# Kernel optimization log

Measured on AMD Instinct MI355X. Metric: run time of the kernel, lower is better.

## Reference

```python
import math
import jax, jax.numpy as jnp
from jax import lax
import numpy as np

D_MODEL = 1024
BATCH = 16
SEQ = 4096
DEPTH = 2
DEC_BATCH = 2
DEC_SEQ = 8192

HEAD_DIM = 64
N_BRANCHES = 4
BRANCH_WIDTH = D_MODEL // 4
RET_HEADS = BRANCH_WIDTH // HEAD_DIM
RET_CHUNK = 128
ROPE_BASE = 10000.0
CONV_CH = BRANCH_WIDTH
CONV_WIDTH = 31
GRID_W = 64
NA_HEADS = BRANCH_WIDTH // HEAD_DIM
NA_WIN_ROWS = 8
NA_WIN_COLS = 16
NA_QBLK_COLS = 16
NA_KBLK_COLS = NA_QBLK_COLS + NA_WIN_COLS
SWA_Q_HEADS = BRANCH_WIDTH // HEAD_DIM
SWA_KV_HEADS = SWA_Q_HEADS // 2
SWA_WINDOW = 128
SWA_BLOCK = 128
T5_BUCKETS = 32
T5_MAX_DIST = 128
D_FF = 4 * D_MODEL
NORM_EPS = 1e-6
NEG_INF = -1e30
IN_SIZES = (BRANCH_WIDTH, BRANCH_WIDTH, BRANCH_WIDTH, BRANCH_WIDTH,
            CONV_CH, CONV_CH,
            BRANCH_WIDTH, BRANCH_WIDTH, BRANCH_WIDTH,
            BRANCH_WIDTH, SWA_KV_HEADS * HEAD_DIM, SWA_KV_HEADS * HEAD_DIM)
IN_COLS = sum(IN_SIZES)


def rmsnorm(x, gain):
    xf = x.astype(jnp.float32)
    y = xf * lax.rsqrt(jnp.mean(xf * xf, axis=-1, keepdims=True) + NORM_EPS)
    return (y * gain.astype(jnp.float32)).astype(x.dtype)


def layernorm(x, gain, bias):
    xf = x.astype(jnp.float32)
    mu = jnp.mean(xf, axis=-1, keepdims=True)
    var = jnp.mean(jnp.square(xf - mu), axis=-1, keepdims=True)
    y = (xf - mu) * lax.rsqrt(var + NORM_EPS)
    return (y * gain.astype(jnp.float32) + bias.astype(jnp.float32)).astype(x.dtype)


def rotary(x, pos):
    half = x.shape[-1] // 2
    inv = ROPE_BASE ** (-np.arange(half, dtype=np.float32) / half)
    ang = pos[:, None] * inv[None, :]
    cos = jnp.cos(ang)[None, :, None, :].astype(x.dtype)
    sin = jnp.sin(ang)[None, :, None, :].astype(x.dtype)
    x1, x2 = x[..., :half], x[..., half:]
    return jnp.concatenate([x1 * cos - x2 * sin, x1 * sin + x2 * cos], axis=-1)


def retention_scan(q, k, v, log_g, include_diag):
    B, T, H, dk = q.shape
    dv = v.shape[-1]
    C = RET_CHUNK
    N = T // C

    def chunks(t):
        return t.reshape(B, N, C, H, t.shape[-1]).transpose(0, 3, 1, 2, 4)

    qc, kc, vc = chunks(q), chunks(k), chunks(v)
    pos = np.arange(C, dtype=np.float32)
    diff = pos[:, None] - pos[None, :]
    mask = (diff >= 0) if include_diag else (diff > 0)
    decay = jnp.exp(jnp.where(mask, diff[None] * log_g[:, None, None], -jnp.inf)).astype(q.dtype)
    scores = jnp.einsum('bhncd,bhnmd->bhncm', qc, kc) * decay[:, None]
    o_intra = jnp.einsum('bhncm,bhnme->bhnce', scores, vc)
    zeta = jnp.exp((C - 1 - pos)[None, :] * log_g[:, None]).astype(q.dtype)[:, None, :, None]
    xi = jnp.exp((pos + 1)[None, :] * log_g[:, None]).astype(q.dtype)[:, None, :, None]
    chunk_state = jnp.einsum('bhnmd,bhnme->nbhde', kc * zeta, vc)
    g_chunk = jnp.exp(C * log_g).astype(q.dtype)[None, :, None, None]

    def step(R, u):
        return g_chunk * R + u, R

    _, R_prev = lax.scan(step, jnp.zeros((B, H, dk, dv), q.dtype), chunk_state)
    o_inter = jnp.einsum('bhncd,nbhde->bhnce', qc * xi, R_prev)
    return (o_intra + o_inter).transpose(0, 2, 3, 1, 4).reshape(B, T, H, dv)


def retention_branch(q, k, v, g, decay_logit, gn_gain):
    B, T, _ = q.shape
    pos = jnp.arange(T, dtype=jnp.float32)
    q = rotary(q.reshape(B, T, RET_HEADS, HEAD_DIM), pos) * (HEAD_DIM ** -0.5)
    k = rotary(k.reshape(B, T, RET_HEADS, HEAD_DIM), pos)
    v = v.reshape(B, T, RET_HEADS, HEAD_DIM)
    log_g = jax.nn.log_sigmoid(decay_logit.astype(jnp.float32))
    fwd = retention_scan(q, k, v, log_g[0], True)
    bwd = retention_scan(q[:, ::-1], k[:, ::-1], v[:, ::-1], log_g[1], False)[:, ::-1]
    of = (fwd + bwd).astype(jnp.float32)
    mu = jnp.mean(of, axis=-1, keepdims=True)
    var = jnp.mean(jnp.square(of - mu), axis=-1, keepdims=True)
    o = ((of - mu) * lax.rsqrt(var + NORM_EPS)).reshape(B, T, BRANCH_WIDTH) * gn_gain.astype(jnp.float32)
    return o.astype(g.dtype) * jax.nn.silu(g)


def conv_branch(a, b, dw_kernel, dw_bias, ln_gain, ln_bias):
    u = a * jax.nn.sigmoid(b)
    y = lax.conv_general_dilated(u, dw_kernel[:, None, :], window_strides=(1,),
                                 padding=[(CONV_WIDTH // 2, CONV_WIDTH // 2)],
                                 dimension_numbers=('NWC', 'WIO', 'NWC'),
                                 feature_group_count=CONV_CH) + dw_bias
    return jax.nn.silu(layernorm(y, ln_gain, ln_bias))


def neighborhood_attention(q, k, v, rpb):
    B, T, H, d = q.shape
    rows = T // GRID_W
    wr = min(NA_WIN_ROWS, rows)
    nblk = GRID_W // NA_QBLK_COLS
    qcol = np.arange(GRID_W).reshape(nblk, NA_QBLK_COLS)
    win_start = np.clip(qcol - NA_WIN_COLS // 2, 0, GRID_W - NA_WIN_COLS)
    kblk_start = np.minimum(win_start[:, 0], GRID_W - NA_KBLK_COLS)
    kcol = kblk_start[:, None] + np.arange(NA_KBLK_COLS)
    rel = kcol[:, None, :] - win_start[:, :, None]
    col_mask = (rel >= 0) & (rel < NA_WIN_COLS)
    dc_idx = np.clip(kcol[:, None, :] - qcol[:, :, None] + NA_WIN_COLS - 1, 0, 2 * NA_WIN_COLS - 2)
    kg = k.reshape(B, rows, GRID_W, H, d)[:, :, kcol]
    vg = v.reshape(B, rows, GRID_W, H, d)[:, :, kcol]
    qg = q.reshape(B, rows, nblk, NA_QBLK_COLS, H, d).transpose(1, 0, 2, 3, 4, 5)
    rpb32 = rpb.astype(jnp.float32)
    scale = d ** -0.5

    def row_block(args):
        r, q_r = args
        start = jnp.clip(r - wr // 2, 0, rows - wr)
        k_r = lax.dynamic_slice_in_dim(kg, start, wr, axis=1)
        v_r = lax.dynamic_slice_in_dim(vg, start, wr, axis=1)
        s = jnp.einsum('bjqhd,bijkhd->bhjqik', q_r, k_r).astype(jnp.float32) * scale
        dr_idx = start + jnp.arange(wr) - r + NA_WIN_ROWS - 1
        bias = rpb32[:, dr_idx][:, :, dc_idx]
        s = s + bias.transpose(0, 2, 3, 1, 4)[None]
        s = jnp.where(col_mask[:, :, None, :], s, NEG_INF)
        p = jax.nn.softmax(s.reshape(B, H, nblk, NA_QBLK_COLS, wr * NA_KBLK_COLS), axis=-1)
        p = p.reshape(s.shape).astype(v.dtype)
        return jnp.einsum('bhjqik,bijkhd->bjqhd', p, v_r)

    out = lax.map(row_block, (jnp.arange(rows), qg))
    return out.transpose(1, 0, 2, 3, 4, 5).reshape(B, T, H * d)


def t5_bucket(rel):
    half = T5_BUCKETS // 2
    exact = half // 2
    n = np.abs(rel)
    large = exact + (np.log(np.maximum(n, 1) / exact) / math.log(T5_MAX_DIST / exact) * (half - exact)).astype(np.int64)
    large = np.minimum(large, half - 1)
    return (rel > 0).astype(np.int64) * half + np.where(n < exact, n, large)


def sliding_window_attention(q, k, v, t5_bias, sink):
    B, T, Hq, d = q.shape
    Hkv = k.shape[2]
    G = Hq // Hkv
    nb = T // SWA_BLOCK
    KB = 3 * SWA_BLOCK
    qb = q.reshape(B, nb, SWA_BLOCK, Hkv, G, d)

    def band(t):
        tb = t.reshape(B, nb, SWA_BLOCK, Hkv, d)
        tp = jnp.pad(tb, ((0, 0), (1, 1), (0, 0), (0, 0), (0, 0)))
        return jnp.concatenate([tp[:, :-2], tp[:, 1:-1], tp[:, 2:]], axis=2)

    kb, vb = band(k), band(v)
    kpos = np.arange(KB) - SWA_BLOCK
    rel = kpos[None, :] - np.arange(SWA_BLOCK)[:, None]
    abs_kpos = np.arange(nb)[:, None] * SWA_BLOCK + kpos[None, :]
    valid = (np.abs(rel) <= SWA_WINDOW)[None] & ((abs_kpos >= 0) & (abs_kpos < T))[:, None, :]
    bias = t5_bias.astype(jnp.float32)[t5_bucket(rel)]
    bias = bias.transpose(2, 0, 1).reshape(Hkv, G, 1, SWA_BLOCK, KB)
    s = jnp.einsum('bnqhgd,bnshd->bhgnqs', qb, kb).astype(jnp.float32) * (d ** -0.5) + bias
    s = jnp.where(valid, s, NEG_INF)
    sk = sink.astype(jnp.float32).reshape(Hkv, G, 1, 1)
    m = jnp.maximum(jnp.max(s, axis=-1), sk)
    p = jnp.exp(s - m[..., None])
    denom = jnp.sum(p, axis=-1) + jnp.exp(sk - m)
    p = (p / denom[..., None]).astype(v.dtype)
    out = jnp.einsum('bhgnqs,bnshd->bnqhgd', p, vb)
    return out.reshape(B, T, Hq * d)


def mixer(h, w_in, ret_decay_logit, ret_gn_gain, conv_dw_kernel, conv_dw_bias, conv_ln_gain, conv_ln_bias,
          na_rpb, swa_sink, t5_bias, w_branch, w_merge, w_out):
    B, T, _ = h.shape
    split_points = [int(s) for s in np.cumsum(IN_SIZES)[:-1]]
    rq, rk, rv, rg, ca, cb, nq, nk, nv, sq, sk, sv = jnp.split(h @ w_in, split_points, axis=-1)
    ret = retention_branch(rq, rk, rv, rg, ret_decay_logit, ret_gn_gain)
    conv = conv_branch(ca, cb, conv_dw_kernel, conv_dw_bias, conv_ln_gain, conv_ln_bias)
    na = neighborhood_attention(nq.reshape(B, T, NA_HEADS, HEAD_DIM), nk.reshape(B, T, NA_HEADS, HEAD_DIM),
                                nv.reshape(B, T, NA_HEADS, HEAD_DIM), na_rpb)
    swa = sliding_window_attention(sq.reshape(B, T, SWA_Q_HEADS, HEAD_DIM), sk.reshape(B, T, SWA_KV_HEADS, HEAD_DIM),
                                   sv.reshape(B, T, SWA_KV_HEADS, HEAD_DIM), t5_bias, swa_sink)
    branches = (ret, conv, na, swa)
    merged = jax.nn.sigmoid(h @ w_merge[0]) * (branches[0] @ w_branch[0])
    for i in range(1, N_BRANCHES):
        merged = merged + jax.nn.sigmoid(h @ w_merge[i]) * (branches[i] @ w_branch[i])
    return merged @ w_out


def trunk(x, c, w_ada, b_ada, norm_gain, w_in, ret_decay_logit, ret_gn_gain, conv_dw_kernel, conv_dw_bias,
          conv_ln_gain, conv_ln_bias, na_rpb, swa_sink, t5_bias, w_branch, w_merge, w_out, w_ff1, w_ff2, final_gain):
    for l in range(DEPTH):
        mod = jax.nn.silu(c) @ w_ada[l] + b_ada[l]
        sh1, sc1, g1, sh2, sc2, g2 = [m[:, None, :] for m in jnp.split(mod, 6, axis=-1)]
        h = rmsnorm(x, norm_gain[l, 0]) * (1 + sc1) + sh1
        x = x + g1 * mixer(h, w_in[l], ret_decay_logit[l], ret_gn_gain[l], conv_dw_kernel[l], conv_dw_bias[l],
                           conv_ln_gain[l], conv_ln_bias[l], na_rpb[l], swa_sink[l], t5_bias,
                           w_branch[l], w_merge[l], w_out[l])
        h = rmsnorm(x, norm_gain[l, 1]) * (1 + sc2) + sh2
        x = x + g2 * (jnp.square(jax.nn.relu(h @ w_ff1[l])) @ w_ff2[l])
    return rmsnorm(x, final_gain)


def setup_inputs(seed: int = 0) -> dict:
    key = jax.random.key(seed)
    ks = jax.random.split(key, 24)

    def nrm(k, shape, scale):
# ... rest of the reference not shown
```

## Files before the change

kernel.hip:

```cpp
#include <hip/hip_runtime.h>
#include <hip/hip_cooperative_groups.h>
#include <cstdio>
namespace cg = cooperative_groups;

typedef unsigned short u16;
typedef short bf16x8 __attribute__((ext_vector_type(8)));
typedef float f32x4 __attribute__((ext_vector_type(4)));
#define DEVI __device__ __forceinline__

constexpr int M = 81920;
constexpr int MP = 65536;
constexpr int SMEM_BYTES = 131072;
constexpr int NTHR = 512;
constexpr int MH = M;

struct Params {
  const float* in[23];
  float* out;
  unsigned char* ws;
};

constexpr size_t SZ_WIN = 3072ull * 1024, SZ_WMERGE = 4ull * 1024 * 1024, SZ_WBRANCH = 4ull * 1024 * 256,
                 SZ_WOUT = 1024ull * 1024, SZ_WFF = 4096ull * 1024;
constexpr size_t OFF_WIN = 0;
// ... 14 lines not shown
constexpr size_t OFF_RG = OFF_RVT + C256;
constexpr size_t OFF_CA = OFF_RG + C256;
constexpr size_t OFF_CB = OFF_CA + C256;
constexpr size_t OFF_NQ = OFF_CB + C256;
constexpr size_t OFF_NK = OFF_NQ + C256;
constexpr size_t OFF_NVT = OFF_NK + C256;
constexpr size_t OFF_SQ = OFF_NVT + C256;
constexpr size_t OFF_SK = OFF_SQ + C256;
constexpr size_t OFF_SVT = OFF_SK + C128;
constexpr size_t OFF_U = OFF_SVT + C128;
constexpr size_t OFF_R = OFF_U + 2560ull * 2 * 4096 * 4;
constexpr size_t OFF_BR = OFF_R + 2560ull * 2 * 4096 * 2;
constexpr size_t OFF_END = OFF_BR + (size_t)M * 1024 * 2;
constexpr size_t OFF_BAR = OFF_END;
constexpr size_t WS_NEED = OFF_BAR + 1024;
constexpr size_t OFF_MERGED = OFF_H;
constexpr size_t OFF_GATES = OFF_X;
static_assert(OFF_GATES + (size_t)MH * 4096 * 2 <= OFF_END, "gates fit");
constexpr size_t OFF_HID = OFF_X;
static_assert(OFF_HID + (size_t)M * 4096 * 2 <= OFF_END, "hid fits");

DEVI u16 f2bf(float f) {
  unsigned u = __float_as_uint(f);
  u += 0x7fffu + ((u >> 16) & 1u);
  return (u16)(u >> 16);
}
DEVI float bf2f(u16 h) { return __uint_as_float(((unsigned)h) << 16); }
typedef __bf16 bf16x2_t __attribute__((ext_vector_type(2)));
typedef float f32x2_t __attribute__((ext_vector_type(2)));
DEVI unsigned pack2(float a, float b) {
  f32x2_t v = {a, b};
// ... 82 lines not shown
  }
}

#define LAS __attribute__((address_space(3)))
namespace g8 {
constexpr int BM = 256, BK = 64, HALF = 128, HTB = HALF * BK * 2, NXCD = 8, WGM = 8;
DEVI int lds_byte(int r, int c) {
  const int st = (r >> 4) * 2 + (c >> 5), rr = r & 15, cc = c & 31, ob = rr * 64 + cc * 2;
  return st * 1024 + (ob ^ (((ob >> 9) & 1) << 5));
}
DEVI void stage_rc(int b, int& R, int& C) {
  const int st = b / 1024, sb = b % 1024, swz = sb ^ (((sb >> 9) & 1) << 5);
  R = (st >> 1) * 16 + swz / 64;
  C = (st & 1) * 32 + (swz % 64) / 2;
}
struct Unit { int pm, pn, aux; size_t aoff, boff; };
struct Order {
  int nM, nN, nwg, G, c, K;
  DEVI void init(int nM_, int nN_, int G_, int c_, int K_ = 1024) { nM = nM_; nN = nN_; nwg = nM * nN; G = G_; c = c_; K = K_; }
  DEVI bool next(int i, Unit& u) const {
    const long L = (long)i * G + c;
    if (L >= nwg) return false;
    int wgid = (int)L;
    {
      const int q = nwg / NXCD, r = nwg % NXCD, xcd = wgid % NXCD, off = wgid / NXCD;
      wgid = (xcd < r ? xcd * (q + 1) : r * (q + 1) + (xcd - r) * q) + off;
    }
    const int nig = WGM * nN, gid = wgid / nig, fm = gid * WGM, gsz = (nM - fm) < WGM ? (nM - fm) : WGM;
    u.pm = fm + ((wgid % nig) % gsz);
    u.pn = (wgid % nig) / gsz;
    u.aux = 0;
    u.aoff = (size_t)u.pm * 512 * K;
    u.boff = (size_t)u.pn * 512 * K;
    return true;
  }
};

DEVI int perm32(int rho) { const int n = rho >> 4, i = rho & 15; return 8 * (i >> 2) + 4 * n + (i & 3); }
template <bool PERM, class Epi, class Sched>
DEVI void gemm_phase(LAS unsigned char* lds, const u16* gA, const u16* gBt, const int K, const Sched& S, const Epi& E) {
  const int tid = otid(), wid = __builtin_amdgcn_readfirstlane(tid >> 6), lane = tid & 63, wr = wid >> 2, wc = wid & 3,
            fr = lane & 15, fq = lane >> 4;
  const int nt = K / BK;
  unsigned voffA[2], voffB[2];
#pragma unroll
  for (int i = 0; i < 2; ++i) {
    int R, C;
    stage_rc(tid * 16 + i * 8192, R, C);
    voffA[i] = (unsigned)(R * K + C) * 2u;
    const int Rb = PERM ? ((R & ~31) + perm32(R & 31)) : R;
    voffB[i] = (unsigned)(Rb * K + C) * 2u;
  }
  const size_t kstep = (size_t)(BK * 2);
  const size_t hstep = (size_t)HALF * K * 2;
  const unsigned ldsw = (unsigned)wid * 1024u;
  const int aoff = lds_byte(wr * 64 + fr, fq * 8), boff = lds_byte(wc * 32 + fr, fq * 8);
#define G8_SA(b, h) (((b) * 2 + (h)) * HTB)
#define G8_SB(b, h) ((4 + (b) * 2 + (h)) * HTB)
// ... 19 lines not shown
      for (int m = 0; m < 4; ++m)
#pragma unroll
        for (int n = 0; n < 2; ++n) acc[a][b][m][n] = f32x4{0.f, 0.f, 0.f, 0.f};
  bf16x8 At[4][2], B0[2][2], B1[2][2];
  const char* cA = (const char*)gA + cur.aoff;
  const char* cB = (const char*)gBt + cur.boff;
  G8_STAGEV(G8_SB(0, 0), cB, voffB); G8_STAGEV(G8_SA(0, 0), cA, voffA); G8_STAGEV(G8_SB(0, 1), cB + hstep, voffB); G8_STAGEV(G8_SA(0, 1), cA + hstep, voffA);
  if (wr == 1) G8_BAR;
  G8_WAIT_V(4); G8_BAR;
  G8_STAGEV(G8_SB(1, 0), cB + kstep, voffB); G8_STAGEV(G8_SA(1, 0), cA + kstep, voffA); G8_STAGEV(G8_SB(1, 1), cB + hstep + kstep, voffB);
  G8_WAIT_V(6); G8_BAR;
  for (;;) {
    const bool has_next = S.next(ui + 1, nxt);
    const char* nA = has_next ? (const char*)gA + nxt.aoff : cA;
    const char* nB = has_next ? (const char*)gBt + nxt.boff : cB;
    for (int t = 0; t < nt; t += 2) {
      const bool last = (t == nt - 2);
      const char* a1 = cA + (size_t)(t + 1) * kstep;
      const char* a2 = last ? nA : cA + (size_t)(t + 2) * kstep;
      const char* b2 = last ? nB : cB + (size_t)(t + 2) * kstep;
      const char* a3 = a2 + kstep;
      const char* b3 = b2 + kstep;
      G8_LDB(B0, 0, 0); G8_SCHED; G8_LDA(At, 0, 0); G8_STAGEV(G8_SA(1, 1), a1 + hstep, voffA);
      G8_WAIT_L(8); G8_BAR; G8_WAIT_L(0); G8_MMA(0, 0, At, B0); G8_BAR; G8_SCHED;
      G8_LDB(B1, 0, 1); G8_STAGEV(G8_SB(0, 0), b2, voffB);
      G8_BAR; G8_WAIT_L(0); G8_MMA(0, 1, At, B1); G8_BAR;
      G8_LDA(At, 0, 1); G8_STAGEV(G8_SA(0, 0), a2, voffA);
      G8_BAR; G8_WAIT_L(0); G8_MMA(1, 0, At, B0); G8_BAR; G8_SCHED;
      G8_STAGEV(G8_SB(0, 1), b2 + hstep, voffB);
      G8_WAIT_V(6); G8_BAR; G8_MMA(1, 1, At, B1); G8_BAR;
// ... 129 lines not shown
      const int tile = db >> 2, b = db & 3;
      const int base = tile < 2 ? tile * 256 : (tile < 7 ? (tile + 1) * 256 : (tile + 2) * 256);
      srcc = base + b * 64;
      perm = tile < 2;
    } else {
      const int d2 = db - 32, tile = d2 >> 2, b = d2 & 3;
      if (tile == 0) srcc = 512 + b * 64;
      else if (tile == 1) srcc = 2048 + b * 64;
      else if (tile == 2) srcc = 256 + b * 64;
      else srcc = b < 2 ? 2688 + b * 64 : 2560 + (b - 2) * 64;
      perm = false;
    }
  }
};
template <class MapF>
DEVI void xpose_convert(const float* __restrict__ src, int K, int N, int NB, u16* __restrict__ dst, int rot, float* smf, MapF map) {
  const int tid = otid();
  const int ntile = (K >> 6) * NB;
  const int G = gridDim.x;
  int start = (int)obid() - (rot % G);
  if (start < 0) start += G;
  for (int t = start; t < ntile; t += G) {
    const int k0 = (t / NB) << 6, db = t % NB;
    int srcc; bool perm;
    map(db, srcc, perm);
    {
      const int ch = tid & 15, kr = tid >> 4;
#pragma unroll
      for (int ps = 0; ps < 2; ++ps) {
        int k = ps * 32 + kr;
        float4 v = *(const float4*)(src + (size_t)(k0 + k) * N + srcc + ch * 4);
        float* d = smf + k * 65 + ch * 4;
        d[0] = v.x; d[1] = v.y; d[2] = v.z; d[3] = v.w;
      }
    }
    __syncthreads();
    {
      const int kc = tid & 7, n = tid >> 3;
      const int nc = perm ? ((n >> 5) * 16 + (n & 15) + ((n >> 4) & 1) * 32) : n;
      const float* sp = smf + (kc * 8) * 65 + nc;
      uint4 o;
      o.x = pack2(sp[0], sp[65]);
      o.y = pack2(sp[2 * 65], sp[3 * 65]);
      o.z = pack2(sp[4 * 65], sp[5 * 65]);
      o.w = pack2(sp[6 * 65], sp[7 * 65]);
      *(uint4*)(dst + (size_t)(db * 64 + n) * K + k0 + kc * 8) = o;
    }
    __syncthreads();
  }
}

DEVI void phase0(const Params& p, unsigned char* smem) {
  float* smf = (float*)smem;
  for (int it = obid(); it < 384; it += gridDim.x) mod_item(p, it, smf);
  rope_table(p);
  int rot = 384;
  for (int l = 0; l < 2; ++l) {
    xpose_convert(p.in[7] + (size_t)l * 2816 * 1024, 1024, 2816, 48, (u16*)(p.ws + OFF_WIN) + (size_t)l * SZ_WIN, rot, smf, MapWin());
    rot += 768;
    for (int i = 0; i < 4; ++i) {
      xpose_convert(p.in[18] + ((size_t)l * 4 + i) * 1024 * 1024, 1024, 1024, 16,
                    (u16*)(p.ws + OFF_WMERGE) + ((size_t)l * 4 + i) * 1024 * 1024, rot, smf, MapPlain());
      rot += 256;
    }
    for (int i = 0; i < 4; ++i) {
      xpose_convert(p.in[17] + ((size_t)l * 4 + i) * 256 * 1024, 256, 1024, 16,
                    (u16*)(p.ws + OFF_WBRANCH) + ((size_t)l * 4 + i) * 256 * 1024, rot, smf, MapPlain());
      rot += 64;
    }
    xpose_convert(p.in[19] + (size_t)l * SZ_WOUT, 1024, 1024, 16, (u16*)(p.ws + OFF_WOUT) + (size_t)l * SZ_WOUT, rot, smf, MapPlain());
    rot += 256;
    xpose_convert(p.in[20] + (size_t)l * SZ_WFF, 1024, 4096, 64, (u16*)(p.ws + OFF_WFF1) + (size_t)l * SZ_WFF, rot, smf, MapPlain());
    rot += 1024;
    xpose_convert(p.in[21] + (size_t)l * SZ_WFF, 4096, 1024, 16, (u16*)(p.ws + OFF_WFF2) + (size_t)l * SZ_WFF, rot, smf, MapPlain());
    rot += 1024;
  }
}

DEVI void phase_norm(const Params& p, int layer, int which) {
  const int lane = otid() & 63, wid = otid() >> 6;
  const float* mod = (const float*)(p.ws + OFF_MOD);
  u16* H = hbuf(p);
// ... 256 lines not shown
  g8::Order S;
  S.init(M / 256, 8, gridDim.x, obid(), 1024);
  EpiG1Nat e1{p.ws};
  g8::gemm_phase<false>((LAS unsigned char*)smem, H, W, 1024, S, e1);
  g8::Order S2;
  S2.init(4, M / 256, gridDim.x, obid(), 1024);
  EpiG1Tr e2{p.ws};
  g8::gemm_phase<false>((LAS unsigned char*)smem, W + (size_t)2048 * 1024, H, 1024, S2, e2);
}

DEVI void phase_ret_u(const Params& p, int layer) {
  const int lane = otid() & 63, wid = otid() >> 6, fr = lane & 15, fq = lane >> 4;
  const u16* RKT = (const u16*)(p.ws + OFF_RKT);
  const u16* RVT = (const u16*)(p.ws + OFF_RVT);
  float* U = (float*)(p.ws + OFF_U);
  for (int u2 = obid() * 8 + wid; u2 < 5120; u2 += gridDim.x * 8) {
    const int u = u2 >> 1;
    const int h = u & 3, cgi = u >> 2, tok0 = cgi * 128;
    const float l2f = log_sigmoid(p.in[8][(layer * 2 + 0) * 4 + h]) * 1.4426950408889634f;
    const float l2b = log_sigmoid(p.in[8][(layer * 2 + 1) * 4 + h]) * 1.4426950408889634f;
#pragma unroll 1
    for (int hf = (u2 & 1); hf <= (u2 & 1); ++hf) {
      f32x4 aF[4][2], aB[4][2];
      zero_acc<4, 2>(aF);
      zero_acc<4, 2>(aB);
#pragma unroll 1
      for (int ks = 0; ks < 4; ++ks) {
        const int m0 = ks * 32 + fq * 8;
        bf16x8 av[4];
#pragma unroll
        for (int dvt = 0; dvt < 4; ++dvt)
          av[dvt] = *(const bf16x8*)(RVT + (size_t)(h * 64 + dvt * 16 + fr) * M + tok0 + m0);
#pragma unroll
        for (int d2 = 0; d2 < 2; ++d2) {
          const int dkt = hf * 2 + d2;
          uint4 kr = *(const uint4*)(RKT + (size_t)(h * 64 + dkt * 16 + fr) * M + tok0 + m0);
          const unsigned kw[4] = {kr.x, kr.y, kr.z, kr.w};
// ... 24 lines not shown
        for (int d2 = 0; d2 < 2; ++d2)
#pragma unroll
          for (int j = 0; j < 4; ++j) {
            const int idx = (dvt * 16 + fq * 4 + j) * 64 + (hf * 2 + d2) * 16 + fr;
            uf[idx] = aF[dvt][d2][j];
            ub[idx] = aB[dvt][d2][j];
          }
    }
  }
}

DEVI void phase_ret_scan(const Params& p, int layer) {
  const float* U = (const float*)(p.ws + OFF_U);
  u16* R = (u16*)(p.ws + OFF_R);
  const int total = 72 * 2 * 4096;
  if (gridDim.x * NTHR == 131072) {
    const int t = obid() * NTHR + otid();
    const int e = t & 4095, dir = (t >> 12) & 1, h = (t >> 13) & 3, b0 = t >> 15;
    const float gC = expf(128.f * log_sigmoid(p.in[8][(layer * 2 + dir) * 4 + h]));
    float run[4] = {0.f, 0.f, 0.f, 0.f};
#pragma unroll 1
    for (int bb = 0; bb < 2; ++bb) {
      float uv[4][16];
#pragma unroll
      for (int q = 0; q < 4; ++q)
#pragma unroll
        for (int k = 0; k < 16; ++k) {
          const int n = dir == 0 ? (bb * 16 + k) : (31 - (bb * 16 + k));
          uv[q][k] = U[((size_t)(((b0 + 4 * q) * 32 + n) * 4 + h) * 2 + dir) * 4096 + e];
        }
      asm volatile("" ::: "memory");
#pragma unroll
      for (int q = 0; q < 4; ++q)
#pragma unroll
        for (int k = 0; k < 16; ++k) {
          const int n = dir == 0 ? (bb * 16 + k) : (31 - (bb * 16 + k));
          R[((size_t)(((b0 + 4 * q) * 32 + n) * 4 + h) * 2 + dir) * 4096 + e] = f2bf(run[q]);
          run[q] = gC * run[q] + uv[q][k];
        }
    }
    if (t < 65536) {
      const int base = 512 + (t >> 15) * 64;
      float rs = 0.f;
#pragma unroll 1
      for (int bb = 0; bb < 4; ++bb) {
        float uv[16];
#pragma unroll
        for (int k = 0; k < 16; ++k) {
          const int n = dir == 0 ? (bb * 16 + k) : (63 - (bb * 16 + k));
          uv[k] = U[((size_t)((base + n) * 4 + h) * 2 + dir) * 4096 + e];
        }
        asm volatile("" ::: "memory");
#pragma unroll
        for (int k = 0; k < 16; ++k) {
          const int n = dir == 0 ? (bb * 16 + k) : (63 - (bb * 16 + k));
          R[((size_t)((base + n) * 4 + h) * 2 + dir) * 4096 + e] = f2bf(rs);
          rs = gC * rs + uv[k];
        }
      }
    }
    return;
  }
  for (int g = obid() * NTHR + otid(); g < total; g += gridDim.x * NTHR) {
    const int e = g & 4095, dir = (g >> 12) & 1, bh = g >> 13, h = bh & 3, b = bh >> 2;
    int base, N;
    if (b < 16) { base = b * 32; N = 32; } else { base = 512 + (b - 16) * 64; N = 64; }
    const float gC = expf(128.f * log_sigmoid(p.in[8][(layer * 2 + dir) * 4 + h]));
    float run = 0.f;
    const int nb = N >> 4;
#pragma unroll 1
    for (int bb = 0; bb < nb; ++bb) {
      float uv[16];
#pragma unroll
      for (int k = 0; k < 16; ++k) {
        const int n = dir == 0 ? (bb * 16 + k) : (N - 1 - (bb * 16 + k));
        uv[k] = U[((size_t)((base + n) * 4 + h) * 2 + dir) * 4096 + e];
      }
// ... 112 lines not shown
    for (int dt = 0; dt < 4; ++dt)
#pragma unroll
      for (int j = 0; j < 4; ++j) { float d = o[dt][j] - mu; vs += d * d; }
    vs += __shfl_xor(vs, 16);
    vs += __shfl_xor(vs, 32);
    const float rstd = rsqrtf(vs * (1.f / 64.f) + 1e-6f);
#pragma unroll
    for (int dt = 0; dt < 4; ++dt) {
      const int ch = h * 64 + dt * 16 + fq * 4;
      float4 g = *(const float4*)(gn + ch);
      uint2 sg = *(const uint2*)(RG + (size_t)(tok0 + fr) * 256 + ch);
      float r0 = (o[dt][0] - mu) * rstd * g.x * lo16(sg.x);
      float r1 = (o[dt][1] - mu) * rstd * g.y * hi16(sg.x);
      float r2 = (o[dt][2] - mu) * rstd * g.z * lo16(sg.y);
      float r3 = (o[dt][3] - mu) * rstd * g.w * hi16(sg.y);
      *(uint2*)(BR + (size_t)(tok0 + fr) * 256 + ch) = pack4(r0, r1, r2, r3);
    }
    __syncthreads();
  }
}

DEVI void phase_conv(const Params& p, int layer, unsigned char* smem) {
  const int tid = otid(), lane = tid & 63, wid = tid >> 6, half = tid >> 8, ct = tid & 255;
  float* su = (float*)smem + half * (62 * 256);
  const u16* CA = (const u16*)(p.ws + OFF_CA);
  const u16* CB = (const u16*)(p.ws + OFF_CB);
  u16* BR = brbuf(p) + (size_t)1 * M * 256;
  float w[31];
#pragma unroll
  for (int j = 0; j < 31; ++j) w[j] = p.in[10][(layer * 31 + j) * 256 + ct];
  const float bias = p.in[11][layer * 256 + ct];
  const float4 lg = *(const float4*)(p.in[12] + layer * 256 + lane * 4);
  const float4 lbb = *(const float4*)(p.in[13] + layer * 256 + lane * 4);
  for (int it = obid(); it < 1280; it += gridDim.x) {
    const int t0 = (it * 2 + half) * 32;
    int seq, pos0, T;
    tokinfo(t0, seq, pos0, T);
    const int sb = t0 - pos0;
    {
      const int ch = ct & 31, rr = ct >> 5;
#pragma unroll
      for (int ps = 0; ps < 8; ++ps) {
// ... 35 lines not shown
#pragma unroll
    for (int t = 0; t < 32; ++t) su[t * 256 + ct] = y[t];
    __syncthreads();
#pragma unroll 1
    for (int tt = 0; tt < 8; ++tt) {
      const int t = (wid & 3) * 8 + tt;
      float4 v = *(const float4*)(su + t * 256 + lane * 4);
      float sm = wave_sum(v.x + v.y + v.z + v.w);
      const float mu = sm * (1.f / 256.f);
      float d0 = v.x - mu, d1 = v.y - mu, d2 = v.z - mu, d3 = v.w - mu;
      float vs = wave_sum(d0 * d0 + d1 * d1 + d2 * d2 + d3 * d3);
      const float rstd = rsqrtf(vs * (1.f / 256.f) + 1e-6f);
      float z0 = d0 * rstd * lg.x + lbb.x, z1 = d1 * rstd * lg.y + lbb.y, z2 = d2 * rstd * lg.z + lbb.z,
            z3 = d3 * rstd * lg.w + lbb.w;
      z0 *= sigmoidf_(z0); z1 *= sigmoidf_(z1); z2 *= sigmoidf_(z2); z3 *= sigmoidf_(z3);
      *(uint2*)(BR + (size_t)(t0 + t) * 256 + lane * 4) = pack4(z0, z1, z2, z3);
    }
    __syncthreads();
  }
}

DEVI void phase_na(const Params& p, int layer, unsigned char* smem) {
  constexpr int KLD = 68, VLD = 488;
  u16* Ks = (u16*)smem;
  u16* Vs = (u16*)(smem + 65280);
  float* rpb = (float*)(smem + 65280 + 62464);
  const int tid = otid(), lane = tid & 63, wid = tid >> 6, fr = lane & 15, fq = lane >> 4;
  const u16* NQ = (const u16*)(p.ws + OFF_NQ);
  const u16* NK = (const u16*)(p.ws + OFF_NK);
  const u16* NVT = (const u16*)(p.ws + OFF_NVT);
  u16* BR = brbuf(p);
// ... 80 lines not shown
      const u16* vl0 = Vs + fr * VLD + rel0 * 32 + fq * 8;
#pragma unroll
      for (int ks = 0; ks < 8; ++ks) {
        V8 pb;
        pb.h[0] = pack4(s[2 * ks][0] * inv, s[2 * ks][1] * inv, s[2 * ks][2] * inv, s[2 * ks][3] * inv);
        pb.h[1] = pack4(s[2 * ks + 1][0] * inv, s[2 * ks + 1][1] * inv, s[2 * ks + 1][2] * inv, s[2 * ks + 1][3] * inv);
#pragma unroll
        for (int dt = 0; dt < 4; ++dt) {
          V8 va;
          va.u = *(const uint4*)(vl0 + dt * 16 * VLD + ks * 32);
          o[dt] = mfma16(va.v, pb.v, o[dt]);
        }
      }
#pragma unroll
      for (int dt = 0; dt < 4; ++dt)
        *(uint2*)(BR + (size_t)2 * M * 256 + (size_t)(tok0 + fr) * 256 + h * 64 + dt * 16 + fq * 4) =
            pack4(o[dt][0], o[dt][1], o[dt][2], o[dt][3]);
    }
    __syncthreads();
  }
}

DEVI int t5_bucket_dev(int rel) {
  int n = rel < 0 ? -rel : rel;
  int b;
  if (n < 8) b = n;
  else b = 8 + (n >= 12) + (n >= 16) + (n >= 23) + (n >= 32) + (n >= 46) + (n >= 64) + (n >= 91);
  return (rel > 0 ? 16 : 0) + b;
}

DEVI void phase_swa(const Params& p, int layer, unsigned char* smem) {
// ... 86 lines not shown
#pragma unroll
      for (int ks = 0; ks < 9; ++ks) {
        V8 pb;
        pb.h[0] = pack4(s[2 * ks][0] * inv, s[2 * ks][1] * inv, s[2 * ks][2] * inv, s[2 * ks][3] * inv);
        pb.h[1] = pack4(s[2 * ks + 1][0] * inv, s[2 * ks + 1][1] * inv, s[2 * ks + 1][2] * inv, s[2 * ks + 1][3] * inv);
#pragma unroll
        for (int dt = 0; dt < 4; ++dt) {
          V8 va;
          va.u = *(const uint4*)(vl0 + dt * 16 * VLD + ks * 32);
          o[dt] = mfma16(va.v, pb.v, o[dt]);
        }
        asm volatile("" ::: "memory");
      }
#pragma unroll
      for (int dt = 0; dt < 4; ++dt)
        *(uint2*)(BR + (size_t)3 * M * 256 + (size_t)(tok0 + fr) * 256 + hq * 64 + dt * 16 + fq * 4) =
            pack4(o[dt][0], o[dt][1], o[dt][2], o[dt][3]);
    }
    __syncthreads();
  }
}

struct EpiGates {
  u16* G;
  DEVI bool operator()(f32x4 (&acc)[2][2][4][2], const g8::Unit& u, int wr, int wc, int fr, int fq) const {
    u16* o0 = G + (size_t)(u.pm * 256 + wr * 64 + fr) * 4096 + u.pn * 256 + wc * 32 + fq * 8;
#pragma unroll
    for (int ai = 0; ai < 2; ++ai)
#pragma unroll
      for (int m = 0; m < 4; ++m) {
        u16* orow = o0 + (size_t)(ai * 128 + m * 16) * 4096;
#pragma unroll
        for (int bj = 0; bj < 2; ++bj) {
          const f32x4 v0 = acc[ai][bj][m][0], v1 = acc[ai][bj][m][1];
          uint4 w;
          w.x = pack2(sigmoidf_(v0[0]), sigmoidf_(v0[1])); w.y = pack2(sigmoidf_(v0[2]), sigmoidf_(v0[3]));
          w.z = pack2(sigmoidf_(v1[0]), sigmoidf_(v1[1])); w.w = pack2(sigmoidf_(v1[2]), sigmoidf_(v1[3]));
          *(uint4*)(orow + bj * 128) = w;
        }
        asm volatile("" ::: "memory");
      }
    return true;
  }
};
DEVI void phase_gates(const Params& p, int layer, int half, unsigned char* smem) {
  const u16* H = hbuf(p) + (size_t)half * MH * 1024;
  const u16* WM = (const u16*)(p.ws + OFF_WMERGE) + (size_t)layer * SZ_WMERGE;
  g8::Order S;
  S.init(MH / 256, 16, gridDim.x, obid(), 1024);
  EpiGates e{(u16*)(p.ws + OFF_GATES)};
  g8::gemm_phase<true>((LAS unsigned char*)smem, H, WM, 1024, S, e);
}
struct MergeOrder {
  g8::Order inner; int half;
  DEVI bool next(int ui, g8::Unit& u) const {
    if (!inner.next(ui >> 2, u)) return false;
    const int i = ui & 3;
    u.aux = i;
    u.aoff = ((size_t)i * M * 256 + (size_t)(half * MH + u.pm * 256) * 256) * 2;
    u.boff = ((size_t)i * 1024 * 256 + (size_t)u.pn * 256 * 256) * 2;
    return true;
  }
};
struct EpiMerge {
  const u16* GT;
  u16* MG;
  int half;
  DEVI bool operator()(f32x4 (&acc)[2][2][4][2], const g8::Unit& u, int wr, int wc, int fr, int fq) const {
    const int i = u.aux;
    const bool last = (i == 3);
    const int gbo = last ? 0 : 1024;
    const u16* g0 = GT + (size_t)(u.pm * 256 + wr * 64 + fr) * 4096 + i * 1024 + u.pn * 256 + wc * 32 + fq * 8;
    u16* o0 = MG + (size_t)(half * MH + u.pm * 256 + wr * 64 + fr) * 1024 + u.pn * 256 + wc * 32 + fq * 8;
#pragma unroll
    for (int ai = 0; ai < 2; ++ai) {
      uint4 ga[4][2], gb[4][2];
#pragma unroll
      for (int m = 0; m < 4; ++m) {
        const u16* gr = g0 + (size_t)(ai * 128 + m * 16) * 4096;
#pragma unroll
        for (int bj = 0; bj < 2; ++bj) {
          ga[m][bj] = *(const uint4*)(gr + bj * 128);
          gb[m][bj] = *(const uint4*)(gr + gbo + bj * 128);
        }
      }
      asm volatile("" ::: "memory");
#pragma unroll
      for (int m = 0; m < 4; ++m) {
        u16* orow = o0 + (size_t)(ai * 128 + m * 16) * 1024;
#pragma unroll
        for (int bj = 0; bj < 2; ++bj) {
          const uint4 a4 = ga[m][bj], b4 = gb[m][bj];
          f32x4 v0 = acc[ai][bj][m][0], v1 = acc[ai][bj][m][1];
          v0[0] *= lo16(a4.x) * (last ? 1.f : fast_rcp(lo16(b4.x)));
// ... 6 lines not shown
          v1[3] *= hi16(a4.w) * (last ? 1.f : fast_rcp(hi16(b4.w)));
          acc[ai][bj][m][0] = v0;
          acc[ai][bj][m][1] = v1;
          if (last) {
            uint4 w;
            w.x = pack2(v0[0], v0[1]); w.y = pack2(v0[2], v0[3]); w.z = pack2(v1[0], v1[1]); w.w = pack2(v1[2], v1[3]);
            *(uint4*)(orow + bj * 128) = w;
          }
        }
      }
      asm volatile("" ::: "memory");
    }
    return last;
  }
};
DEVI void phase_merge(const Params& p, int layer, int half, unsigned char* smem) {
  MergeOrder S;
  S.inner.init(MH / 256, 4, gridDim.x, obid(), 256);
  S.half = half;
  EpiMerge e{(const u16*)(p.ws + OFF_GATES), hbuf(p), half};
  g8::gemm_phase<true>((LAS unsigned char*)smem, brbuf(p),
                 (const u16*)(p.ws + OFF_WBRANCH) + (size_t)layer * SZ_WBRANCH, 256, S, e);
}

template <bool FIRST>
struct EpiResid {
  u16* xb; const float* mod; int layer, gsel;
  const float* xp; const float* xs;
  DEVI bool operator()(f32x4 (&acc)[2][2][4][2], const g8::Unit& u, int wr, int wc, int fr, int fq) const {
    const int t0 = u.pm * 256;
    int seq, pos0, T;
    tokinfo(t0, seq, pos0, T);
    const float* gp = mod + (size_t)(layer * 18 + seq) * 6144 + gsel * 1024 + u.pn * 256 + wc * 32 + fq * 8;
    float4 g[2][2];
#pragma unroll
    for (int bj = 0; bj < 2; ++bj)
#pragma unroll
// ... 181 lines not shown
    }
    {
      unsigned* cntA = cb.ctr + 16 * (1 + 2 * l), * cntB = cb.ctr + 16 * (2 + 2 * l);
      phase_ret_u(p, l);
      stage_signal(cntA);
      phase_conv(p, l, smem);
      phase_na(p, l, smem);
      stage_wait(cntA);
      phase_ret_scan(p, l);
      stage_signal(cntB);
      phase_swa(p, l, smem);
      stage_wait(cntB);
      phase_ret_out(p, l, smem);
      ctr_barrier(cb);
    }
#pragma unroll 1
    for (int hf = 0; hf < 1; ++hf) {
#pragma unroll 1
      for (int rep = 0; rep < REP_GATES; ++rep) {
      phase_gates(p, l, hf, smem);
      ctr_barrier(cb);
      }
#pragma unroll 1
      for (int rep = 0; rep < REP_MERGE; ++rep) {
      phase_merge(p, l, hf, smem);
      ctr_barrier(cb);
      }
    }
    phase_resid(p, l, hbuf(p), 1024, (const u16*)(p.ws + OFF_WOUT) + (size_t)l * SZ_WOUT, 2, smem);
    ctr_barrier(cb);
    phase_norm(p, l, 1);
    ctr_barrier(cb);
#pragma unroll 1
    for (int rep = 0; rep < REP_FF1; ++rep) {
    phase_ff1(p, l, smem);
    ctr_barrier(cb);
    }
    phase_resid(p, l, (const u16*)(p.ws + OFF_HID), 4096, (const u16*)(p.ws + OFF_WFF2) + (size_t)l * SZ_WFF, 5, smem);
    ctr_barrier(cb);
  }
  phase_final(p);
}

extern "C" void kernel_launch(void* const* d_in, const int* in_sizes, int n_in, void* d_out, int out_size, void* d_ws,
// ... 20 lines not shown
```

Baseline: 7.923 ms.

## Fuse gate and branch-merge GEMMs per output tile with per-block scratch

Replaces the separate gates GEMM phase (writing a full M x 4096 gate tensor) and the merge GEMM phase with a single phase that, per 256x256 output tile, computes the four gate tiles into a per-block scratch and then runs the four branch projections reading gates from that scratch. Branch outputs are now stored interleaved as M x 1024 rows instead of four separate M x 256 planes, and branch weights are packed to match, so the merge GEMM reads contiguous K slices. This removes one grid barrier and the large global gate round-trip, but it adds a per-tile nt field to the GEMM scheduler. It also drops the specialised retention scan path and the split-half retention work units.

```diff
diff --git a/kernel.hip b/kernel.hip
--- a/kernel.hip
+++ b/kernel.hip
@@ -52,7 +52,8 @@
 constexpr size_t OFF_END = OFF_BR + (size_t)M * 1024 * 2;
 constexpr size_t OFF_BAR = OFF_END;
 constexpr size_t WS_NEED = OFF_BAR + 1024;
-constexpr size_t OFF_MERGED = OFF_H;
+constexpr size_t OFF_MERGED = OFF_BR;
+constexpr size_t OFF_GSCR = OFF_X;
 constexpr size_t OFF_GATES = OFF_X;
 static_assert(OFF_GATES + (size_t)MH * 4096 * 2 <= OFF_END, "gates fit");
 constexpr size_t OFF_HID = OFF_X;
@@ -165,7 +166,7 @@
   R = (st >> 1) * 16 + swz / 64;
   C = (st & 1) * 32 + (swz % 64) / 2;
 }
-struct Unit { int pm, pn, aux; size_t aoff, boff; };
+struct Unit { int pm, pn, aux, nt; size_t aoff, boff; };
 struct Order {
   int nM, nN, nwg, G, c, K;
   DEVI void init(int nM_, int nN_, int G_, int c_, int K_ = 1024) { nM = nM_; nN = nN_; nwg = nM * nN; G = G_; c = c_; K = K_; }
@@ -181,6 +182,7 @@
     u.pm = fm + ((wgid % nig) % gsz);
     u.pn = (wgid % nig) / gsz;
     u.aux = 0;
+    u.nt = K >> 6;
     u.aoff = (size_t)u.pm * 512 * K;
     u.boff = (size_t)u.pn * 512 * K;
     return true;
@@ -192,7 +194,6 @@
 DEVI void gemm_phase(LAS unsigned char* lds, const u16* gA, const u16* gBt, const int K, const Sched& S, const Epi& E) {
   const int tid = otid(), wid = __builtin_amdgcn_readfirstlane(tid >> 6), lane = tid & 63, wr = wid >> 2, wc = wid & 3,
             fr = lane & 15, fq = lane >> 4;
-  const int nt = K / BK;
   unsigned voffA[2], voffB[2];
 #pragma unroll
   for (int i = 0; i < 2; ++i) {
@@ -242,6 +243,7 @@
     const bool has_next = S.next(ui + 1, nxt);
     const char* nA = has_next ? (const char*)gA + nxt.aoff : cA;
     const char* nB = has_next ? (const char*)gBt + nxt.boff : cB;
+    const int nt = cur.nt;
     for (int t = 0; t < nt; t += 2) {
       const bool last = (t == nt - 2);
       const char* a1 = cA + (size_t)(t + 1) * kstep;
@@ -401,7 +403,8 @@
   }
 };
 template <class MapF>
-DEVI void xpose_convert(const float* __restrict__ src, int K, int N, int NB, u16* __restrict__ dst, int rot, float* smf, MapF map) {
+DEVI void xpose_convert(const float* __restrict__ src, int K, int N, int NB, u16* __restrict__ dst, int rot, float* smf, MapF map, int DK = 0, int koff = 0) {
+  if (DK == 0) DK = K;
   const int tid = otid();
   const int ntile = (K >> 6) * NB;
   const int G = gridDim.x;
@@ -431,7 +434,7 @@
       o.y = pack2(sp[2 * 65], sp[3 * 65]);
       o.z = pack2(sp[4 * 65], sp[5 * 65]);
       o.w = pack2(sp[6 * 65], sp[7 * 65]);
-      *(uint4*)(dst + (size_t)(db * 64 + n) * K + k0 + kc * 8) = o;
+      *(uint4*)(dst + (size_t)(db * 64 + n) * DK + koff + k0 + kc * 8) = o;
     }
     __syncthreads();
   }
@@ -452,7 +455,7 @@
     }
     for (int i = 0; i < 4; ++i) {
       xpose_convert(p.in[17] + ((size_t)l * 4 + i) * 256 * 1024, 256, 1024, 16,
-                    (u16*)(p.ws + OFF_WBRANCH) + ((size_t)l * 4 + i) * 256 * 1024, rot, smf, MapPlain());
+                    (u16*)(p.ws + OFF_WBRANCH) + (size_t)l * SZ_WBRANCH, rot, smf, MapPlain(), 1024, i * 256);
       rot += 64;
     }
     xpose_convert(p.in[19] + (size_t)l * SZ_WOUT, 1024, 1024, 16, (u16*)(p.ws + OFF_WOUT) + (size_t)l * SZ_WOUT, rot, smf, MapPlain());
@@ -739,13 +742,12 @@
   const u16* RKT = (const u16*)(p.ws + OFF_RKT);
   const u16* RVT = (const u16*)(p.ws + OFF_RVT);
   float* U = (float*)(p.ws + OFF_U);
-  for (int u2 = obid() * 8 + wid; u2 < 5120; u2 += gridDim.x * 8) {
-    const int u = u2 >> 1;
+  for (int u = obid() * 8 + wid; u < 2560; u += gridDim.x * 8) {
     const int h = u & 3, cgi = u >> 2, tok0 = cgi * 128;
     const float l2f = log_sigmoid(p.in[8][(layer * 2 + 0) * 4 + h]) * 1.4426950408889634f;
     const float l2b = log_sigmoid(p.in[8][(layer * 2 + 1) * 4 + h]) * 1.4426950408889634f;
 #pragma unroll 1
-    for (int hf = (u2 & 1); hf <= (u2 & 1); ++hf) {
+    for (int hf = 0; hf < 2; ++hf) {
       f32x4 aF[4][2], aB[4][2];
       zero_acc<4, 2>(aF);
       zero_acc<4, 2>(aB);
@@ -800,53 +802,6 @@
   const float* U = (const float*)(p.ws + OFF_U);
   u16* R = (u16*)(p.ws + OFF_R);
   const int total = 72 * 2 * 4096;
-  if (gridDim.x * NTHR == 131072) {
-    const int t = obid() * NTHR + otid();
-    const int e = t & 4095, dir = (t >> 12) & 1, h = (t >> 13) & 3, b0 = t >> 15;
-    const float gC = expf(128.f * log_sigmoid(p.in[8][(layer * 2 + dir) * 4 + h]));
-    float run[4] = {0.f, 0.f, 0.f, 0.f};
-#pragma unroll 1
-    for (int bb = 0; bb < 2; ++bb) {
-      float uv[4][16];
-#pragma unroll
-      for (int q = 0; q < 4; ++q)
-#pragma unroll
-        for (int k = 0; k < 16; ++k) {
-          const int n = dir == 0 ? (bb * 16 + k) : (31 - (bb * 16 + k));
-          uv[q][k] = U[((size_t)(((b0 + 4 * q) * 32 + n) * 4 + h) * 2 + dir) * 4096 + e];
-        }
-      asm volatile("" ::: "memory");
-#pragma unroll
-      for (int q = 0; q < 4; ++q)
-#pragma unroll
-        for (int k = 0; k < 16; ++k) {
-          const int n = dir == 0 ? (bb * 16 + k) : (31 - (bb * 16 + k));
-          R[((size_t)(((b0 + 4 * q) * 32 + n) * 4 + h) * 2 + dir) * 4096 + e] = f2bf(run[q]);
-          run[q] = gC * run[q] + uv[q][k];
-        }
-    }
-    if (t < 65536) {
-      const int base = 512 + (t >> 15) * 64;
-      float rs = 0.f;
-#pragma unroll 1
-      for (int bb = 0; bb < 4; ++bb) {
-        float uv[16];
-#pragma unroll
-        for (int k = 0; k < 16; ++k) {
-          const int n = dir == 0 ? (bb * 16 + k) : (63 - (bb * 16 + k));
-          uv[k] = U[((size_t)((base + n) * 4 + h) * 2 + dir) * 4096 + e];
-        }
-        asm volatile("" ::: "memory");
-#pragma unroll
-        for (int k = 0; k < 16; ++k) {
-          const int n = dir == 0 ? (bb * 16 + k) : (63 - (bb * 16 + k));
-          R[((size_t)((base + n) * 4 + h) * 2 + dir) * 4096 + e] = f2bf(rs);
-          rs = gC * rs + uv[k];
-        }
-      }
-    }
-    return;
-  }
   for (int g = obid() * NTHR + otid(); g < total; g += gridDim.x * NTHR) {
     const int e = g & 4095, dir = (g >> 12) & 1, bh = g >> 13, h = bh & 3, b = bh >> 2;
     int base, N;
@@ -989,7 +944,7 @@
       float r1 = (o[dt][1] - mu) * rstd * g.y * hi16(sg.x);
       float r2 = (o[dt][2] - mu) * rstd * g.z * lo16(sg.y);
       float r3 = (o[dt][3] - mu) * rstd * g.w * hi16(sg.y);
-      *(uint2*)(BR + (size_t)(tok0 + fr) * 256 + ch) = pack4(r0, r1, r2, r3);
+      *(uint2*)(BR + (size_t)(tok0 + fr) * 1024 + ch) = pack4(r0, r1, r2, r3);
     }
     __syncthreads();
   }
@@ -1000,7 +955,7 @@
   float* su = (float*)smem + half * (62 * 256);
   const u16* CA = (const u16*)(p.ws + OFF_CA);
   const u16* CB = (const u16*)(p.ws + OFF_CB);
-  u16* BR = brbuf(p) + (size_t)1 * M * 256;
+  u16* BR = brbuf(p) + 256;
   float w[31];
 #pragma unroll
   for (int j = 0; j < 31; ++j) w[j] = p.in[10][(layer * 31 + j) * 256 + ct];
@@ -1066,7 +1021,7 @@
       float z0 = d0 * rstd * lg.x + lbb.x, z1 = d1 * rstd * lg.y + lbb.y, z2 = d2 * rstd * lg.z + lbb.z,
             z3 = d3 * rstd * lg.w + lbb.w;
       z0 *= sigmoidf_(z0); z1 *= sigmoidf_(z1); z2 *= sigmoidf_(z2); z3 *= sigmoidf_(z3);
-      *(uint2*)(BR + (size_t)(t0 + t) * 256 + lane * 4) = pack4(z0, z1, z2, z3);
+      *(uint2*)(BR + (size_t)(t0 + t) * 1024 + lane * 4) = pack4(z0, z1, z2, z3);
     }
     __syncthreads();
   }
@@ -1177,7 +1132,7 @@
       }
 #pragma unroll
       for (int dt = 0; dt < 4; ++dt)
-        *(uint2*)(BR + (size_t)2 * M * 256 + (size_t)(tok0 + fr) * 256 + h * 64 + dt * 16 + fq * 4) =
+        *(uint2*)(BR + (size_t)(tok0 + fr) * 1024 + 512 + h * 64 + dt * 16 + fq * 4) =
             pack4(o[dt][0], o[dt][1], o[dt][2], o[dt][3]);
     }
     __syncthreads();
@@ -1294,22 +1249,39 @@
       }
 #pragma unroll
       for (int dt = 0; dt < 4; ++dt)
-        *(uint2*)(BR + (size_t)3 * M * 256 + (size_t)(tok0 + fr) * 256 + hq * 64 + dt * 16 + fq * 4) =
+        *(uint2*)(BR + (size_t)(tok0 + fr) * 1024 + 768 + hq * 64 + dt * 16 + fq * 4) =
             pack4(o[dt][0], o[dt][1], o[dt][2], o[dt][3]);
     }
     __syncthreads();
   }
 }
 
-struct EpiGates {
-  u16* G;
+struct TileOrder {
+  int pm, pn; bool gate; size_t a0, b0;
+  DEVI bool next(int ui, g8::Unit& u) const {
+    if (ui >= 4) return false;
+    u.pm = pm; u.pn = pn; u.aux = ui;
+    if (gate) {
+      u.nt = 16;
+      u.aoff = a0 + (size_t)pm * 256 * 1024 * 2;
+      u.boff = b0 + ((size_t)ui * 1024 + pn * 256) * 1024 * 2;
+    } else {
+      u.nt = 4;
+      u.aoff = a0 + ((size_t)pm * 256 * 1024 + ui * 256) * 2;
+      u.boff = b0 + ((size_t)pn * 256 * 1024 + ui * 256) * 2;
+    }
+    return true;
+  }
+};
+struct EpiGateTile {
+  u16* scr;
   DEVI bool operator()(f32x4 (&acc)[2][2][4][2], const g8::Unit& u, int wr, int wc, int fr, int fq) const {
-    u16* o0 = G + (size_t)(u.pm * 256 + wr * 64 + fr) * 4096 + u.pn * 256 + wc * 32 + fq * 8;
+    u16* o0 = scr + u.aux * 65536 + (wr * 64 + fr) * 256 + wc * 32 + fq * 8;
 #pragma unroll
     for (int ai = 0; ai < 2; ++ai)
 #pragma unroll
       for (int m = 0; m < 4; ++m) {
-        u16* orow = o0 + (size_t)(ai * 128 + m * 16) * 4096;
+        u16* orow = o0 + (ai * 128 + m * 16) * 256;
 #pragma unroll
         for (int bj = 0; bj < 2; ++bj) {
           const f32x4 v0 = acc[ai][bj][m][0], v1 = acc[ai][bj][m][1];
@@ -1323,41 +1295,20 @@
     return true;
   }
 };
-DEVI void phase_gates(const Params& p, int layer, int half, unsigned char* smem) {
-  const u16* H = hbuf(p) + (size_t)half * MH * 1024;
-  const u16* WM = (const u16*)(p.ws + OFF_WMERGE) + (size_t)layer * SZ_WMERGE;
-  g8::Order S;
-  S.init(MH / 256, 16, gridDim.x, obid(), 1024);
-  EpiGates e{(u16*)(p.ws + OFF_GATES)};
-  g8::gemm_phase<true>((LAS unsigned char*)smem, H, WM, 1024, S, e);
-}
-struct MergeOrder {
-  g8::Order inner; int half;
-  DEVI bool next(int ui, g8::Unit& u) const {
-    if (!inner.next(ui >> 2, u)) return false;
-    const int i = ui & 3;
-    u.aux = i;
-    u.aoff = ((size_t)i * M * 256 + (size_t)(half * MH + u.pm * 256) * 256) * 2;
-    u.boff = ((size_t)i * 1024 * 256 + (size_t)u.pn * 256 * 256) * 2;
-    return true;
-  }
-};
-struct EpiMerge {
-  const u16* GT;
-  u16* MG;
-  int half;
+struct EpiMergeTile {
+  const u16* scr; u16* MG;
   DEVI bool operator()(f32x4 (&acc)[2][2][4][2], const g8::Unit& u, int wr, int wc, int fr, int fq) const {
     const int i = u.aux;
     const bool last = (i == 3);
-    const int gbo = last ? 0 : 1024;
-    const u16* g0 = GT + (size_t)(u.pm * 256 + wr * 64 + fr) * 4096 + i * 1024 + u.pn * 256 + wc * 32 + fq * 8;
-    u16* o0 = MG + (size_t)(half * MH + u.pm * 256 + wr * 64 + fr) * 1024 + u.pn * 256 + wc * 32 + fq * 8;
+    const int gbo = last ? 0 : 65536;
+    const u16* g0 = scr + i * 65536 + (wr * 64 + fr) * 256 + wc * 32 + fq * 8;
+    u16* o0 = MG + (size_t)(u.pm * 256 + wr * 64 + fr) * 1024 + u.pn * 256 + wc * 32 + fq * 8;
 #pragma unroll
     for (int ai = 0; ai < 2; ++ai) {
       uint4 ga[4][2], gb[4][2];
 #pragma unroll
       for (int m = 0; m < 4; ++m) {
-        const u16* gr = g0 + (size_t)(ai * 128 + m * 16) * 4096;
+        const u16* gr = g0 + (ai * 128 + m * 16) * 256;
 #pragma unroll
         for (int bj = 0; bj < 2; ++bj) {
           ga[m][bj] = *(const uint4*)(gr + bj * 128);
@@ -1394,13 +1345,25 @@
     return last;
   }
 };
-DEVI void phase_merge(const Params& p, int layer, int half, unsigned char* smem) {
-  MergeOrder S;
-  S.inner.init(MH / 256, 4, gridDim.x, obid(), 256);
-  S.half = half;
-  EpiMerge e{(const u16*)(p.ws + OFF_GATES), hbuf(p), half};
-  g8::gemm_phase<true>((LAS unsigned char*)smem, brbuf(p),
-                 (const u16*)(p.ws + OFF_WBRANCH) + (size_t)layer * SZ_WBRANCH, 256, S, e);
+DEVI void phase_gm(const Params& p, int layer, unsigned char* smem) {
+  g8::Order tiles;
+  tiles.init(M / 256, 4, gridDim.x, obid(), 1024);
+  u16* scr = (u16*)(p.ws + OFF_GSCR) + (size_t)obid() * 4 * 65536;
+#pragma unroll 1
+  for (int r = 0;; ++r) {
+    g8::Unit tu;
+    if (!tiles.next(r, tu)) break;
+    {
+      TileOrder S{tu.pm, tu.pn, true, 0, OFF_WMERGE + (size_t)layer * SZ_WMERGE * 2};
+      EpiGateTile e{scr};
+      g8::gemm_phase<true>((LAS unsigned char*)smem, hbuf(p), (const u16*)p.ws, 1024, S, e);
+    }
+    {
+      TileOrder S{tu.pm, tu.pn, false, (size_t)M * 1024 * 2, OFF_WBRANCH + (size_t)layer * SZ_WBRANCH * 2};
+      EpiMergeTile e{scr, (u16*)(p.ws + OFF_MERGED)};
+      g8::gemm_phase<true>((LAS unsigned char*)smem, hbuf(p), (const u16*)p.ws, 1024, S, e);
+    }
+  }
 }
 
 template <bool FIRST>
@@ -1612,20 +1575,9 @@
       phase_ret_out(p, l, smem);
       ctr_barrier(cb);
     }
-#pragma unroll 1
-    for (int hf = 0; hf < 1; ++hf) {
-#pragma unroll 1
-      for (int rep = 0; rep < REP_GATES; ++rep) {
-      phase_gates(p, l, hf, smem);
-      ctr_barrier(cb);
-      }
-#pragma unroll 1
-      for (int rep = 0; rep < REP_MERGE; ++rep) {
-      phase_merge(p, l, hf, smem);
-      ctr_barrier(cb);
-      }
-    }
-    phase_resid(p, l, hbuf(p), 1024, (const u16*)(p.ws + OFF_WOUT) + (size_t)l * SZ_WOUT, 2, smem);
+    phase_gm(p, l, smem);
+    ctr_barrier(cb);
+    phase_resid(p, l, (const u16*)(p.ws + OFF_MERGED), 1024, (const u16*)(p.ws + OFF_WOUT) + (size_t)l * SZ_WOUT, 2, smem);
     ctr_barrier(cb);
     phase_norm(p, l, 1);
     ctr_barrier(cb);
```

Result: no change. 7.864 ms (-0.7%).
